# Kernel optimization log

Hardware: AMD Instinct MI355X
Metric: run time of the kernel (lower is better)

## Reference

```python
import math
import jax, jax.numpy as jnp
from jax import lax
import numpy as np

D_MODEL = 1024
BATCH = 4
SEQ = 4096
DEPTH = 2
DEC_BATCH = 8
DEC_SEQ = 64
PAST_LEN = 1024

CHUNK = 64
DA_HEADS = 4
DA_HEAD_DIM = 64
DA_VDIM = 2 * DA_HEAD_DIM
DA_WIDTH = DA_HEADS * DA_VDIM
ML_HEADS = 4
ML_HEAD_DIM = 64
ML_WIDTH = ML_HEADS * ML_HEAD_DIM
ML_CONV = 4
CM_GROUPS = 4
CM_WIDTH = 256
CM_GROUP_DIM = CM_WIDTH // CM_GROUPS
CM_CHUNK = 128
MIX_WIDTH = DA_WIDTH + ML_WIDTH + CM_WIDTH
SPLIT_SIZES = (DA_WIDTH, DA_WIDTH, DA_WIDTH, ML_WIDTH, ML_WIDTH, ML_WIDTH, ML_HEADS, ML_HEADS, CM_WIDTH, CM_WIDTH)
IN_WIDTH = sum(SPLIT_SIZES)
PEER_HEADS = 8
PEER_KEYS = 128
PEER_EXPERTS = PEER_KEYS * PEER_KEYS
PEER_QDIM = 256
PEER_HALF = PEER_QDIM // 2
PEER_TOPK = 16
PEER_BLOCK = 128
REL_BUCKETS = 32
REL_MAX_DIST = 128
QBLOCK = 128
EPS = 1e-6
NEG_INF = -1e30


def rmsnorm(x, g):
    xf = x.astype(jnp.float32)
    y = xf * lax.rsqrt(jnp.mean(xf * xf, axis=-1, keepdims=True) + EPS)
    return (y * g.astype(jnp.float32)).astype(x.dtype)


def split_proj(p):
    offs = [int(o) for o in np.cumsum(SPLIT_SIZES)[:-1]]
    return jnp.split(p, offs, axis=-1)


def rel_bucket(rel):
    half = REL_BUCKETS // 2
    max_exact = half // 2
    ret = jnp.where(rel > 0, half, 0)
    n = jnp.abs(rel)
    nf = jnp.maximum(n, 1).astype(jnp.float32)
    large = max_exact + (jnp.log(nf / max_exact) / math.log(REL_MAX_DIST / max_exact)
                         * (half - max_exact)).astype(jnp.int32)
    large = jnp.minimum(large, half - 1)
    return ret + jnp.where(n < max_exact, n, large)


def rel_bias(q_pos, k_pos, table):
    b = rel_bucket(k_pos[None, :] - q_pos[:, None])
    return jnp.transpose(table[b], (2, 0, 1)).astype(jnp.float32)


def diff_weights(q, k, bias, mask, lam):
    s = jnp.einsum('bqhcd,bkhcd->bhcqk', q, k).astype(jnp.float32) * (DA_HEAD_DIM ** -0.5)
    s = s + bias[None, :, None]
    if mask is not None:
        s = jnp.where(mask, s, NEG_INF)
    p = jax.nn.softmax(s, axis=-1)
    return p[:, :, 0] - lam * p[:, :, 1]


def diff_attention_prompt(q, k, v, rel_table, lam):
    B, S = q.shape[0], q.shape[1]
    nb = S // QBLOCK
    kk = k.reshape(B, S, DA_HEADS, 2, DA_HEAD_DIM)
    k_pos = jnp.arange(S)
    qb = jnp.moveaxis(q.reshape(B, nb, QBLOCK, DA_HEADS, 2, DA_HEAD_DIM), 1, 0)

    def block(args):
        qi, bi = args
        q_pos = bi * QBLOCK + jnp.arange(QBLOCK)
        mask = (k_pos[None, :] // CHUNK) <= (q_pos[:, None] // CHUNK)
        a = diff_weights(qi, kk, rel_bias(q_pos, k_pos, rel_table), mask, lam)
        return jnp.einsum('bhqk,bkhv->bqhv', a.astype(v.dtype), v)

    o = lax.map(block, (qb, jnp.arange(nb)))
    return jnp.moveaxis(o, 0, 1).reshape(B, S, DA_HEADS, DA_VDIM)


def diff_attention_step(q, k_all, v_all, rel_table, lam, past_len):
    B, L = q.shape[0], q.shape[1]
    K = k_all.shape[1]
    kk = k_all.reshape(B, K, DA_HEADS, 2, DA_HEAD_DIM)
    q_pos = past_len + jnp.arange(L)
    k_pos = jnp.arange(K)
    a = diff_weights(q, kk, rel_bias(q_pos, k_pos, rel_table), None, lam)
    return jnp.einsum('bhqk,bkhv->bqhv', a.astype(v_all.dtype), v_all)


def causal_conv(x, prev, w, b):
    L = x.shape[1]
    xp = jnp.concatenate([prev, x], axis=1)
    y = b
    for i in range(ML_CONV):
        y = y + xp[:, i:i + L] * w[i]
    return y, xp[:, xp.shape[1] - (ML_CONV - 1):]


def mlstm_chunk(state, inp):
    C, n, m = state
    q, k, v, ig, lf = inp
    L = q.shape[2]
    F = jnp.cumsum(lf, axis=-1)
    causal = jnp.tril(jnp.ones((L, L), dtype=bool))
    D = jnp.where(causal, F[..., :, None] - F[..., None, :] + ig[..., None, :], NEG_INF)
    inter = F + m[..., None]
    m_t = jnp.maximum(inter, jnp.max(D, axis=-1))
    Sw = jnp.einsum('bhtd,bhsd->bhts', q, k) * jnp.exp(D - m_t[..., None])
    iw = jnp.exp(inter - m_t)
    num = jnp.einsum('bhts,bhsv->bhtv', Sw, v) + iw[..., None] * jnp.einsum('bhtd,bhdv->bhtv', q, C)
    den = jnp.sum(Sw, axis=-1) + iw * jnp.einsum('bhtd,bhd->bht', q, n)
    h = num / jnp.maximum(jnp.abs(den), jnp.exp(-m_t))[..., None]
    FL = F[..., -1]
    tail = FL[..., None] - F + ig
    m_new = jnp.maximum(FL + m, jnp.max(tail, axis=-1))
    wc = jnp.exp(FL + m - m_new)
    ws = jnp.exp(tail - m_new[..., None])
    C_new = wc[..., None, None] * C + jnp.einsum('bhs,bhsd,bhsv->bhdv', ws, k, v)
    n_new = wc[..., None] * n + jnp.einsum('bhs,bhsd->bhd', ws, k)
    return (C_new, n_new, m_new), h


def peer(x2d, w_q, sub_keys, u_tab, v_tab):
    T = x2d.shape[0]
    Tp = ((T + PEER_BLOCK - 1) // PEER_BLOCK) * PEER_BLOCK
    xb = jnp.pad(x2d, ((0, Tp - T), (0, 0))).reshape(Tp // PEER_BLOCK, PEER_BLOCK, D_MODEL)
    keys = sub_keys.astype(jnp.float32)

    def block(xi):
        q = (xi @ w_q).astype(jnp.float32).reshape(PEER_BLOCK, PEER_HEADS, PEER_QDIM)
        q = q * lax.rsqrt(jnp.mean(q * q, axis=-1, keepdims=True) + EPS)
        q = q.reshape(PEER_BLOCK, PEER_HEADS, 2, PEER_HALF)
        s = jnp.einsum('thcd,hckd->thck', q, keys)
        v1, i1 = lax.top_k(s[:, :, 0], PEER_TOPK)
        v2, i2 = lax.top_k(s[:, :, 1], PEER_TOPK)
        cand = (v1[..., :, None] + v2[..., None, :]).reshape(PEER_BLOCK, PEER_HEADS, PEER_TOPK * PEER_TOPK)
        vs, ci = lax.top_k(cand, PEER_TOPK)
        e = (jnp.take_along_axis(i1, ci // PEER_TOPK, axis=-1) * PEER_KEYS
             + jnp.take_along_axis(i2, ci % PEER_TOPK, axis=-1))
        g = jax.nn.softmax(vs, axis=-1)
        act = jax.nn.gelu(jnp.einsum('thkd,td->thk', u_tab[e], xi).astype(jnp.float32), approximate=False)
        return jnp.einsum('thk,thkd->td', (g * act).astype(v_tab.dtype), v_tab[e])

    y = lax.map(block, xb).reshape(Tp, D_MODEL)
    return y[:T]


def layer(x, past, l, rel_table, norm1_g, w_in, da_lambda, da_subln_g, ml_conv_w, ml_conv_b,
          ml_wq, ml_wk, ml_gate_b, ml_norm_g, ml_skip, cm_norm_g, cm_ws, cm_b, w_out,
          norm2_g, peer_wq, peer_keys, peer_u, peer_v):
    B, L = x.shape[0], x.shape[1]
    f32 = jnp.float32
    lam_init = 0.8 - 0.6 * math.exp(-0.3 * l)
    xn = rmsnorm(x, norm1_g)
    qa, ka, va, mc, mv, mo, mi, mf, cu, cv = split_proj(xn @ w_in)

    q = qa.reshape(B, L, DA_HEADS, 2, DA_HEAD_DIM)
    k_rows = ka.reshape(B, L, DA_HEADS, 2 * DA_HEAD_DIM)
    v_rows = va.reshape(B, L, DA_HEADS, DA_VDIM)
    lp = da_lambda.astype(f32)
    lam = jnp.exp(jnp.sum(lp[0] * lp[1])) - jnp.exp(jnp.sum(lp[2] * lp[3])) + lam_init
    if past is None:
        o_da = diff_attention_prompt(q, k_rows, v_rows, rel_table, lam)
    else:
        past_k, past_v = past[0], past[1]
        k_all = jnp.concatenate([past_k, k_rows], axis=1)
        v_all = jnp.concatenate([past_v, v_rows], axis=1)
        o_da = diff_attention_step(q, k_all, v_all, rel_table, lam, past_k.shape[1])
    o_da = (rmsnorm(o_da, da_subln_g) * (1.0 - lam_init)).reshape(B, L, DA_WIDTH)

    prev = jnp.zeros((B, ML_CONV - 1, ML_WIDTH), x.dtype) if past is None else past[5]
    cc, conv_new = causal_conv(mc, prev, ml_conv_w, ml_conv_b)
    cc = jax.nn.silu(cc)
    cch = cc.reshape(B, L, ML_HEADS, ML_HEAD_DIM)
    qm = jnp.einsum('blhd,hde->bhle', cch, ml_wq).astype(f32)
    km = jnp.einsum('blhd,hde->bhle', cch, ml_wk).astype(f32) * (ML_HEAD_DIM ** -0.5)
    vm = jnp.transpose(mv.reshape(B, L, ML_HEADS, ML_HEAD_DIM), (0, 2, 1, 3)).astype(f32)
    ig = jnp.transpose((mi + ml_gate_b[0]).astype(f32), (0, 2, 1))
    lf = jax.nn.log_sigmoid(jnp.transpose((mf + ml_gate_b[1]).astype(f32), (0, 2, 1)))
    if past is None:
        nc = L // CHUNK
        state0 = (jnp.zeros((B, ML_HEADS, ML_HEAD_DIM, ML_HEAD_DIM), f32),
                  jnp.zeros((B, ML_HEADS, ML_HEAD_DIM), f32),
                  jnp.zeros((B, ML_HEADS), f32))

        def to_chunks(t):
            return jnp.moveaxis(t.reshape(t.shape[:2] + (nc, CHUNK) + t.shape[3:]), 2, 0)

        (C_new, n_new, m_new), hs = lax.scan(
            mlstm_chunk, state0,
            (to_chunks(qm), to_chunks(km), to_chunks(vm), to_chunks(ig), to_chunks(lf)))
        h = jnp.moveaxis(hs, 0, 2).reshape(B, ML_HEADS, L, ML_HEAD_DIM)
    else:
        (C_new, n_new, m_new), h = mlstm_chunk(
            (past[2].astype(f32), past[3].astype(f32), past[4].astype(f32)), (qm, km, vm, ig, lf))
    h = jnp.transpose(h, (0, 2, 1, 3))
    hn = rmsnorm(h, ml_norm_g.reshape(ML_HEADS, ML_HEAD_DIM)).reshape(B, L, ML_WIDTH).astype(x.dtype)
    o_ml = (hn + ml_skip * cc) * jax.nn.sigmoid(mo)

    u = jax.nn.gelu(cu, approximate=False)
    vcm = rmsnorm(jax.nn.gelu(cv, approximate=False), cm_norm_g)
    ws = cm_ws * jnp.tril(jnp.ones((CM_CHUNK, CM_CHUNK), cm_ws.dtype))
    vg = vcm.reshape(B, L, CM_GROUPS, CM_GROUP_DIM)
    if past is None:
        nchunk = L // CM_CHUNK
        vgc = vg.reshape(B, nchunk, CM_CHUNK, CM_GROUPS, CM_GROUP_DIM)
        mixed = jnp.einsum('gts,bnsgd->bntgd', ws, vgc) + cm_b.T[None, None, :, :, None]
        mixed = mixed.reshape(B, L, CM_WIDTH)
    else:
        mixed = jnp.einsum('gts,bsgd->btgd', ws[:, :L, :L], vg) + cm_b[:, :L].T[None, :, :, None]
        mixed = mixed.reshape(B, L, CM_WIDTH)
    o_cm = u * mixed

    x = x + jnp.concatenate([o_da, o_ml, o_cm], axis=-1) @ w_out
# ... rest of the reference not shown
```

## Files before the change

kernel.hip:

```cpp
#include <hip/hip_runtime.h>
#include <hip/hip_cooperative_groups.h>
#include <cstdio>
#include <cstdint>

namespace cg = cooperative_groups;

typedef unsigned short bf16_t;
typedef __attribute__((ext_vector_type(8))) __bf16 bf16x8;
typedef __attribute__((ext_vector_type(2))) __bf16 bf16x2;
typedef __attribute__((ext_vector_type(16))) float f32x16;
typedef __attribute__((ext_vector_type(2))) float f32x2;

#define D_MODEL 1024
#define NTOK 16896
#define NPROMPT 16384
#define SEQ 4096
#define NIN 2816
#define EPS 1e-6f
#define LOG2E 1.4426950408889634f
#define SKEYS 1088
#define NCU_UNITS 1056

constexpr size_t O_Y_P = 0;
constexpr size_t O_Y_S = O_Y_P + 16777216;
// ... 74 lines not shown
constexpr size_t WS_sc = al256(WS_qp + ((size_t)NTOK*2048*2));
constexpr size_t WS_eidx = al256(WS_sc + ((size_t)NTOK*2048*4));
constexpr size_t WS_egate = al256(WS_eidx + ((size_t)NTOK*128*4));
constexpr size_t WS_esu = al256(WS_egate + ((size_t)NTOK*128*4));
constexpr size_t WS_ssp = al256(WS_esu + ((size_t)NTOK*128*4));
constexpr size_t WS_END_PEER = al256(WS_ssp + ((size_t)NTOK*32*4));
constexpr size_t WS_NEED = WS_END_MIXER > WS_END_PEER ? WS_END_MIXER : WS_END_PEER;

struct Params {
  const float* in[30];
  float* out;
  char* ws;
  __device__ __forceinline__ const float* x_prompt() const { return in[0]; }
  __device__ __forceinline__ const float* x_sample() const { return in[1]; }
  __device__ __forceinline__ const float* cache_k() const { return in[2]; }
  __device__ __forceinline__ const float* cache_v() const { return in[3]; }
  __device__ __forceinline__ const float* w_in() const { return in[9]; }
  __device__ __forceinline__ const float* da_lambda() const { return in[10]; }
  __device__ __forceinline__ const float* rel_table() const { return in[12]; }
  __device__ __forceinline__ const float* w_out() const { return in[23]; }
  __device__ __forceinline__ const float* peer_wq() const { return in[25]; }
  __device__ __forceinline__ const float* peer_keys() const { return in[26]; }
  __device__ __forceinline__ const float* peer_u() const { return in[27]; }
  __device__ __forceinline__ const float* peer_v() const { return in[28]; }
  __device__ __forceinline__ const float* st_c() const { return reinterpret_cast<const float*>(ws + WS_sp) + SP_st_c; }
  __device__ __forceinline__ const float* st_n() const { return reinterpret_cast<const float*>(ws + WS_sp) + SP_st_n; }
  __device__ __forceinline__ const float* st_m() const { return reinterpret_cast<const float*>(ws + WS_sp) + SP_st_m; }
  __device__ __forceinline__ const float* st_conv() const { return reinterpret_cast<const float*>(ws + WS_sp) + SP_st_conv; }
  __device__ __forceinline__ const float* norm1_g() const { return reinterpret_cast<const float*>(ws + WS_sp) + SP_norm1_g; }
  __device__ __forceinline__ const float* da_subln_g() const { return reinterpret_cast<const float*>(ws + WS_sp) + SP_da_subln_g; }
  __device__ __forceinline__ const float* ml_conv_w() const { return reinterpret_cast<const float*>(ws + WS_sp) + SP_ml_conv_w; }
  __device__ __forceinline__ const float* ml_conv_b() const { return reinterpret_cast<const float*>(ws + WS_sp) + SP_ml_conv_b; }
  __device__ __forceinline__ const float* ml_wq() const { return reinterpret_cast<const float*>(ws + WS_sp) + SP_ml_wq; }
  __device__ __forceinline__ const float* ml_wk() const { return reinterpret_cast<const float*>(ws + WS_sp) + SP_ml_wk; }
  __device__ __forceinline__ const float* ml_gate_b() const { return reinterpret_cast<const float*>(ws + WS_sp) + SP_ml_gate_b; }
  __device__ __forceinline__ const float* ml_norm_g() const { return reinterpret_cast<const float*>(ws + WS_sp) + SP_ml_norm_g; }
  __device__ __forceinline__ const float* ml_skip() const { return reinterpret_cast<const float*>(ws + WS_sp) + SP_ml_skip; }
  __device__ __forceinline__ const float* cm_norm_g() const { return reinterpret_cast<const float*>(ws + WS_sp) + SP_cm_norm_g; }
  __device__ __forceinline__ const float* cm_ws() const { return reinterpret_cast<const float*>(ws + WS_sp) + SP_cm_ws; }
  __device__ __forceinline__ const float* cm_b() const { return reinterpret_cast<const float*>(ws + WS_sp) + SP_cm_b; }
  __device__ __forceinline__ const float* norm2_g() const { return reinterpret_cast<const float*>(ws + WS_sp) + SP_norm2_g; }
  __device__ __forceinline__ const float* final_g() const { return reinterpret_cast<const float*>(ws + WS_sp) + SP_final_g; }
  __device__ __forceinline__ float* lam() const { return reinterpret_cast<float*>(ws + WS_lam); }
  __device__ __forceinline__ float* lut() const { return reinterpret_cast<float*>(ws + WS_lut); }
  __device__ __forceinline__ float* sp() const { return reinterpret_cast<float*>(ws + WS_sp); }
  __device__ __forceinline__ bf16_t* wt_in() const { return reinterpret_cast<bf16_t*>(ws + WS_wt_in); }
  __device__ __forceinline__ float* wg() const { return reinterpret_cast<float*>(ws + WS_wg); }
  __device__ __forceinline__ bf16_t* wt_out() const { return reinterpret_cast<bf16_t*>(ws + WS_wt_out); }
  __device__ __forceinline__ bf16_t* wt_pq() const { return reinterpret_cast<bf16_t*>(ws + WS_wt_pq); }
  __device__ __forceinline__ bf16_t* keysb() const { return reinterpret_cast<bf16_t*>(ws + WS_keysb); }
  __device__ __forceinline__ unsigned char* ub8() const { return reinterpret_cast<unsigned char*>(ws + WS_ub8); }
  __device__ __forceinline__ unsigned char* vb8() const { return reinterpret_cast<unsigned char*>(ws + WS_vb8); }
  __device__ __forceinline__ float* us() const { return reinterpret_cast<float*>(ws + WS_us); }
  __device__ __forceinline__ float* vs() const { return reinterpret_cast<float*>(ws + WS_vs); }
  __device__ __forceinline__ bf16_t* Kbs() const { return reinterpret_cast<bf16_t*>(ws + WS_Kbs); }
  __device__ __forceinline__ bf16_t* Vts() const { return reinterpret_cast<bf16_t*>(ws + WS_Vts); }
  __device__ __forceinline__ float* x() const { return reinterpret_cast<float*>(ws + WS_x); }
  __device__ __forceinline__ bf16_t* xn() const { return reinterpret_cast<bf16_t*>(ws + WS_xn); }
  __device__ __forceinline__ bf16_t* Qb() const { return reinterpret_cast<bf16_t*>(ws + WS_Qb); }
  __device__ __forceinline__ bf16_t* Kb() const { return reinterpret_cast<bf16_t*>(ws + WS_Kb); }
  __device__ __forceinline__ bf16_t* Vt() const { return reinterpret_cast<bf16_t*>(ws + WS_Vt); }
  __device__ __forceinline__ float* P5() const { return reinterpret_cast<float*>(ws + WS_P5); }
  __device__ __forceinline__ float* ig() const { return reinterpret_cast<float*>(ws + WS_ig); }
  __device__ __forceinline__ float* lf() const { return reinterpret_cast<float*>(ws + WS_lf); }
  __device__ __forceinline__ float* Fc() const { return reinterpret_cast<float*>(ws + WS_Fc); }
  __device__ __forceinline__ float* cc() const { return reinterpret_cast<float*>(ws + WS_cc); }
  __device__ __forceinline__ float* qm() const { return reinterpret_cast<float*>(ws + WS_qm); }
  __device__ __forceinline__ float* km() const { return reinterpret_cast<float*>(ws + WS_km); }
  __device__ __forceinline__ float* mst() const { return reinterpret_cast<float*>(ws + WS_mst); }
  __device__ __forceinline__ float* mnx() const { return reinterpret_cast<float*>(ws + WS_mnx); }
  __device__ __forceinline__ float* wcs() const { return reinterpret_cast<float*>(ws + WS_wcs); }
  __device__ __forceinline__ float* FLs() const { return reinterpret_cast<float*>(ws + WS_FLs); }
  __device__ __forceinline__ float* mxt() const { return reinterpret_cast<float*>(ws + WS_mxt); }
  __device__ __forceinline__ float* U() const { return reinterpret_cast<float*>(ws + WS_U); }
  __device__ __forceinline__ float* un() const { return reinterpret_cast<float*>(ws + WS_un); }
  __device__ __forceinline__ float* Cst() const { return reinterpret_cast<float*>(ws + WS_Cst); }
  __device__ __forceinline__ float* nst() const { return reinterpret_cast<float*>(ws + WS_nst); }
  __device__ __forceinline__ bf16_t* qp() const { return reinterpret_cast<bf16_t*>(ws + WS_qp); }
  __device__ __forceinline__ float* sc() const { return reinterpret_cast<float*>(ws + WS_sc); }
  __device__ __forceinline__ int* eidx() const { return reinterpret_cast<int*>(ws + WS_eidx); }
  __device__ __forceinline__ float* egate() const { return reinterpret_cast<float*>(ws + WS_egate); }
  __device__ __forceinline__ float* esu() const { return reinterpret_cast<float*>(ws + WS_esu); }
  __device__ __forceinline__ float* ssp() const { return reinterpret_cast<float*>(ws + WS_ssp); }
};

__device__ __forceinline__ unsigned pack2(float a, float b) {
  f32x2 v = {a, b};
  bf16x2 r = __builtin_convertvector(v, bf16x2);
  return *reinterpret_cast<unsigned*>(&r);
}
__device__ __forceinline__ bf16_t f2bf(float a) { return (bf16_t)(pack2(a, 0.f) & 0xFFFFu); }
__device__ __forceinline__ float bf_lo(unsigned u) { return __uint_as_float(u << 16); }
__device__ __forceinline__ float bf_hi(unsigned u) { return __uint_as_float(u & 0xFFFF0000u); }
__device__ __forceinline__ float gelu_exact(float x) { return 0.5f * x * (1.f + erff(x * 0.70710678118654752f)); }
__device__ __forceinline__ float sigmoidf_(float x) { return 1.f / (1.f + __expf(-x)); }
template <int CTRL>
__device__ __forceinline__ float dpp_f(float v) {
  return __builtin_bit_cast(float, __builtin_amdgcn_update_dpp(0, __builtin_bit_cast(int, v), CTRL, 0xf, 0xf, true));
}
__device__ __forceinline__ float swap16_sum(float x) {
  auto s = __builtin_amdgcn_permlane16_swap(__float_as_uint(x), __float_as_uint(x), false, false);
  return __uint_as_float(s[0]) + __uint_as_float(s[1]);
}
__device__ __forceinline__ float swap32_sum(float x) {
  auto s = __builtin_amdgcn_permlane32_swap(__float_as_uint(x), __float_as_uint(x), false, false);
  return __uint_as_float(s[0]) + __uint_as_float(s[1]);
}
__device__ __forceinline__ float swap16_max(float x) {
  auto s = __builtin_amdgcn_permlane16_swap(__float_as_uint(x), __float_as_uint(x), false, false);
  return fmaxf(__uint_as_float(s[0]), __uint_as_float(s[1]));
}
__device__ __forceinline__ float swap32_max(float x) {
  auto s = __builtin_amdgcn_permlane32_swap(__float_as_uint(x), __float_as_uint(x), false, false);
  return fmaxf(__uint_as_float(s[0]), __uint_as_float(s[1]));
}
__device__ __forceinline__ float row16_sum(float v) {
  v += dpp_f<0xB1>(v); v += dpp_f<0x4E>(v); v += dpp_f<0x141>(v); v += dpp_f<0x140>(v);
  return v;
}
__device__ __forceinline__ float row16_max(float v) {
  v = fmaxf(v, dpp_f<0xB1>(v)); v = fmaxf(v, dpp_f<0x4E>(v)); v = fmaxf(v, dpp_f<0x141>(v)); v = fmaxf(v, dpp_f<0x140>(v));
  return v;
}
__device__ __forceinline__ float wave_sum(float v) { return swap32_sum(swap16_sum(row16_sum(v))); }
__device__ __forceinline__ float wave_max(float v) { return swap32_max(swap16_max(row16_max(v))); }
__device__ __forceinline__ const float* xrow_in(const Params& p, int l, int t) {
  if (l == 0) return (t < NPROMPT) ? p.x_prompt() + (size_t)t * D_MODEL : p.x_sample() + (size_t)(t - NPROMPT) * D_MODEL;
  return p.x() + (size_t)t * D_MODEL;
}
__device__ __forceinline__ bf16x8 as_bf16x8(uint4 v) { return *reinterpret_cast<bf16x8*>(&v); }

__device__ __forceinline__ int tid_opaque() { int t = threadIdx.x; asm volatile("" : "+v"(t)); return t; }
__device__ __forceinline__ int sgpr_opaque(int v) { asm volatile("" : "+s"(v)); return v; }
__device__ __forceinline__ int bid_opaque(int v) { asm volatile("" : "+s"(v)); __builtin_assume(v >= 0); __builtin_assume(v < 1024); return v; }
__device__ __forceinline__ int nblk_opaque(int v) { asm volatile("" : "+s"(v)); __builtin_assume(v >= 1); __builtin_assume(v <= 1024); return v; }
#define LAS __attribute__((address_space(3)))
#ifndef PROBE
#define PROBE 0
#endif
#define SMEM_BYTES 73728

__device__ __forceinline__ void transpose_tile(const float* __restrict__ src, int lds, bf16_t* __restrict__ dst, int K, int n0, int k0,
                               int gate_skip, float* tile  ) {
  const int tid = tid_opaque();
  const int c = tid & 63, r0 = tid >> 6;
  int n = n0 + c;
  int col = n + ((gate_skip && n >= 2304) ? 8 : 0);
#pragma unroll 4
  for (int j = 0; j < 16; ++j) {
    int r = r0 + 4 * j;
    tile[r * 65 + c] = src[(size_t)(k0 + r) * lds + col];
  }
  __syncthreads();
  const int nn = tid >> 2, kg = (tid & 3) * 16;
  unsigned w[8];
#pragma unroll
  for (int j = 0; j < 8; ++j) w[j] = pack2(tile[(kg + 2 * j) * 65 + nn], tile[(kg + 2 * j + 1) * 65 + nn]);
  uint4* d = reinterpret_cast<uint4*>(dst + (size_t)(n0 + nn) * K + k0 + kg);
  d[0] = make_uint4(w[0], w[1], w[2], w[3]);
  d[1] = make_uint4(w[4], w[5], w[6], w[7]);
  __syncthreads();
}

__device__ __forceinline__ int rel_bucket_dev(int rel) {
  int ret = rel > 0 ? 16 : 0;
  int n = rel < 0 ? -rel : rel;
// ... 110 lines not shown
    for (size_t i = gtid; i < 512; i += gsz) sp[SP_ml_conv_b + i] = p.in[14][i];
    for (size_t i = gtid; i < 32768; i += gsz) sp[SP_ml_wq + i] = p.in[15][i];
    for (size_t i = gtid; i < 32768; i += gsz) sp[SP_ml_wk + i] = p.in[16][i];
    for (size_t i = gtid; i < 16; i += gsz) sp[SP_ml_gate_b + i] = p.in[17][i];
    for (size_t i = gtid; i < 512; i += gsz) sp[SP_ml_norm_g + i] = p.in[18][i];
    for (size_t i = gtid; i < 512; i += gsz) sp[SP_ml_skip + i] = p.in[19][i];
    for (size_t i = gtid; i < 512; i += gsz) sp[SP_cm_norm_g + i] = p.in[20][i];
    for (size_t i = gtid; i < 131072; i += gsz) sp[SP_cm_ws + i] = p.in[21][i];
    for (size_t i = gtid; i < 1024; i += gsz) sp[SP_cm_b + i] = p.in[22][i];
    for (size_t i = gtid; i < 2048; i += gsz) sp[SP_norm2_g + i] = p.in[24][i];
    for (size_t i = gtid; i < 1024; i += gsz) sp[SP_final_g + i] = p.in[29][i];
  }
  if (bid == 0) {
    for (int i = tid; i < 4 * 256; i += 256) {
      int h = i >> 8, j = i & 255;
      int rel = j - 191; if (rel > 63) rel = 63;
      p.lut()[i] = p.rel_table()[rel_bucket_dev(rel) * 4 + h] * LOG2E;
    }
    if (tid < 2) {
      const float* lp = p.da_lambda() + tid * 256;
      float s01 = 0.f, s23 = 0.f;
      for (int d = 0; d < 64; ++d) { s01 += lp[d] * lp[64 + d]; s23 += lp[128 + d] * lp[192 + d]; }
      float lam_init = 0.8f - 0.6f * expf(-0.3f * (float)tid);
      p.lam()[tid] = expf(s01) - expf(s23) + lam_init;
    }
  }
}

template <int MODE>
__device__ __forceinline__ void ph_rmsnorm(const Params& p, int l, int bid, int nblk) {
  const int lane = tid_opaque() & 63, w = tid_opaque() >> 6;
  const float* g = (MODE == 0) ? p.norm1_g() + l * 1024 : (MODE == 1 ? p.norm2_g() + l * 1024 : p.final_g());
  float4 gv[4];
#pragma unroll
  for (int j = 0; j < 4; ++j) gv[j] = reinterpret_cast<const float4*>(g)[lane + 64 * j];
  for (int t = bid * 4 + w; t < NTOK; t += nblk * 4) {
    const float* xr = (MODE == 0) ? xrow_in(p, l, t) : p.x() + (size_t)t * 1024;
    float4 xv[4];
    float ss = 0.f;
#pragma unroll
    for (int j = 0; j < 4; ++j) {
      xv[j] = reinterpret_cast<const float4*>(xr)[lane + 64 * j];
      ss += xv[j].x * xv[j].x + xv[j].y * xv[j].y + xv[j].z * xv[j].z + xv[j].w * xv[j].w;
    }
    ss = wave_sum(ss);
    float r = rsqrtf(ss * (1.f / 1024.f) + EPS);
#pragma unroll
    for (int j = 0; j < 4; ++j) {
      xv[j].x *= r * gv[j].x; xv[j].y *= r * gv[j].y; xv[j].z *= r * gv[j].z; xv[j].w *= r * gv[j].w;
    }
    if (MODE == 2) {
      float* o = (t < NPROMPT) ? p.out + O_Y_P + (size_t)t * 1024 : p.out + O_Y_S + (size_t)(t - NPROMPT) * 1024;
#pragma unroll
      for (int j = 0; j < 4; ++j) reinterpret_cast<float4*>(o)[lane + 64 * j] = xv[j];
    } else {
      uint2* o = reinterpret_cast<uint2*>(p.xn() + (size_t)t * 1024);
#pragma unroll
      for (int j = 0; j < 4; ++j) o[lane + 64 * j] = make_uint2(pack2(xv[j].x, xv[j].y), pack2(xv[j].z, xv[j].w));
    }
    if (MODE == 0) {
      float pre[8];
#pragma unroll
      for (int i = 0; i < 8; ++i) {
        const float4* wr = reinterpret_cast<const float4*>(p.wg() + ((size_t)l * 8 + i) * 1024);
        float s = 0.f;
#pragma unroll
        for (int j = 0; j < 4; ++j) {
          float4 wv = wr[lane + 64 * j];
          s += xv[j].x * wv.x + xv[j].y * wv.y + xv[j].z * wv.z + xv[j].w * wv.w;
        }
        pre[i] = wave_sum(s);
      }
      if (lane < 4) {
        float a = pre[0]; a = lane == 1 ? pre[1] : a; a = lane == 2 ? pre[2] : a; a = lane == 3 ? pre[3] : a;
        float f = pre[4]; f = lane == 1 ? pre[5] : f; f = lane == 2 ? pre[6] : f; f = lane == 3 ? pre[7] : f;
        p.ig()[(size_t)t * 4 + lane] = a + p.ml_gate_b()[l * 8 + lane];
        float z = f + p.ml_gate_b()[l * 8 + 4 + lane];
        p.lf()[(size_t)t * 4 + lane] = fminf(z, 0.f) - log1pf(expf(-fabsf(z)));
      }
    }
  }
}

enum { EPI_WIN = 0, EPI_WOUT = 1, EPI_PQ = 2, EPI_SC = 3 };

template <int EPI>
__device__ __forceinline__ void gemm_store(const Params& p, int l, int t, int n, float v) {
  if (EPI == EPI_WOUT) {
    const float* xi = xrow_in(p, l, t);
    p.x()[(size_t)t * 1024 + n] = xi[n] + v;
  } else if (EPI == EPI_PQ) {
    p.qp()[(size_t)t * 2048 + n] = f2bf(v);
  } else if (EPI == EPI_SC) {
    p.sc()[(size_t)t * 2048 + n] = v;
  }
}

template <int EPI>
__device__ __forceinline__ void ph_gemm(const Params& p, int l, char* smem, int bid, int nblk) {
  constexpr int NT = (EPI == EPI_WIN) ? 22 : (EPI == EPI_WOUT ? 8 : 16);
  constexpr int MT = NTOK / 128;
  constexpr int K = (EPI == EPI_SC) ? 128 : 1024;
  constexpr int NK = K / 64;
  const bf16_t* A; int lda; const bf16_t* Bt; int ldb;
  if (EPI == EPI_WIN) { A = p.xn(); lda = 1024; Bt = p.wt_in() + (size_t)l * NIN * 1024; ldb = 1024; }
  else if (EPI == EPI_WOUT) { A = p.xn(); lda = 1024; Bt = p.wt_out() + (size_t)l * 1024 * 1024; ldb = 1024; }
  else if (EPI == EPI_PQ) { A = p.xn(); lda = 1024; Bt = p.wt_pq() + (size_t)l * 2048 * 1024; ldb = 1024; }
  else { A = p.qp(); lda = 2048; Bt = p.keysb() + (size_t)l * 16 * 128 * 128; ldb = 128; }

  const int tid = tid_opaque(), lane = tid & 63, w = tid >> 6;
  const int wm = w >> 1, wn = w & 1, lr = lane & 31, lh = lane >> 5;
  char* sA = smem;
  char* sB = smem + 32768;
  const int ld_c = tid & 7, ld_r = tid >> 3;

  const int nx = nblk >> 3;
  constexpr int FG = MT / 8, LR = MT % 8;
  for (int rnd = 0;; ++rnd) {
    const int q = (nblk & 7) ? rnd * nblk + bid : rnd * nblk + (bid & 7) * nx + (bid >> 3);
    if (q >= MT * NT) break;
    int mt, nt;
    if (q < FG * 8 * NT) { const int mg = q / (8 * NT), rem = q % (8 * NT); nt = rem >> 3; mt = mg * 8 + (rem & 7); }
    else { const int q2 = q - FG * 8 * NT; nt = q2 / (LR > 0 ? LR : 1); mt = FG * 8 + q2 % (LR > 0 ? LR : 1); }
    const bf16_t* Ag = A + (size_t)(mt * 128) * lda + ((EPI == EPI_SC) ? nt * 128 : 0);
    const bf16_t* Bg = Bt + (size_t)(nt * 128) * ldb;
    f32x16 acc[2][2];
#pragma unroll
    for (int i = 0; i < 2; ++i)
#pragma unroll
      for (int j = 0; j < 2; ++j)
#pragma unroll
        for (int r = 0; r < 16; ++r) acc[i][j][r] = 0.f;

    const int g_row = w * 32 + (lane >> 3);
    const int g_pc = lane & 7;
    const bf16_t* Ath = Ag + (size_t)g_row * lda;
    const bf16_t* Bth = Bg + (size_t)g_row * ldb;
#define GEMM_STAGE(KT, BUF)                                                                                          \
  _Pragma("unroll") for (int j = 0; j < 4; ++j) {                                                                    \
    const int row = g_row + 8 * j;                                                                                   \
    const int cch = g_pc ^ ((row >> 1) & 7);                                                                         \
    __builtin_amdgcn_global_load_lds((const unsigned*)(Ath + (size_t)(8 * j) * lda + (KT) * 64 + cch * 8),           \
                                     (LAS unsigned*)(sA + (BUF) * 16384 + (w * 4 + j) * 1024 + lane * 16), 16, 0, 0); \
    __builtin_amdgcn_global_load_lds((const unsigned*)(Bth + (size_t)(8 * j) * ldb + (KT) * 64 + cch * 8),           \
                                     (LAS unsigned*)(sB + (BUF) * 16384 + (w * 4 + j) * 1024 + lane * 16), 16, 0, 0); \
  }
    GEMM_STAGE(0, 0)
    __syncthreads();
    for (int kt = 0; kt < NK; ++kt) {
      const int buf = kt & 1;
      if (kt + 1 < NK) { GEMM_STAGE(kt + 1, buf ^ 1) }
      const char* cA = sA + buf * 16384;
      const char* cB = sB + buf * 16384;
#pragma unroll
      for (int ks = 0; ks < 4; ++ks) {
        bf16x8 af[2], bfr[2];
#pragma unroll
        for (int i = 0; i < 2; ++i) {
          int row = wm * 64 + i * 32 + lr; int pc = (ks * 2 + lh) ^ ((row >> 1) & 7);
          af[i] = as_bf16x8(*reinterpret_cast<const uint4*>(cA + row * 128 + pc * 16));
        }
#pragma unroll
        for (int j = 0; j < 2; ++j) {
          int row = wn * 64 + j * 32 + lr; int pc = (ks * 2 + lh) ^ ((row >> 1) & 7);
          bfr[j] = as_bf16x8(*reinterpret_cast<const uint4*>(cB + row * 128 + pc * 16));
        }
#pragma unroll
        for (int i = 0; i < 2; ++i)
#pragma unroll
          for (int j = 0; j < 2; ++j)
            acc[i][j] = __builtin_amdgcn_mfma_f32_32x32x16_bf16(af[i], bfr[j], acc[i][j], 0, 0, 0);
      }
      __syncthreads();
    }
    if (EPI == EPI_PQ) {
      int lane_q = lane; asm volatile("" : "+v"(lane_q));
      const int lr = lane_q & 31, lh = lane_q >> 5;
      char* sA2 = smem;
      char* sB2 = smem + 32768;
      const bf16_t* kg = p.keysb() + ((size_t)l * 16 + nt) * 128 * 128;
#pragma unroll
      for (int jj = 0; jj < 8; ++jj) {
        const int I = w * 8 + jj;
        const int row = I * 4 + (lane_q >> 4);
        const int cch = (lane_q & 15) ^ (row & 15);
        __builtin_amdgcn_global_load_lds((const unsigned*)(kg + (size_t)row * 128 + cch * 8),
                                         (LAS unsigned*)(sB2 + I * 1024 + lane_q * 16), 16, 0, 0);
      }
#pragma unroll
      for (int i = 0; i < 2; ++i) {
        float rs[16];
#pragma unroll
        for (int r = 0; r < 16; ++r) rs[r] = 0.f;
#pragma unroll
        for (int j = 0; j < 2; ++j) {
          const int n = wn * 64 + j * 32 + lr;
#pragma unroll
          for (int r = 0; r < 16; ++r) {
            const int row = wm * 64 + i * 32 + (r & 3) + 8 * (r >> 2) + 4 * lh;
            const float v = acc[i][j][r];
            rs[r] += v * v;
            *reinterpret_cast<bf16_t*>(sA2 + row * 256 + (((n >> 3) ^ (row & 15)) * 16) + (n & 7) * 2) = f2bf(v);
          }
        }
#pragma unroll
        for (int r = 0; r < 16; ++r) {
          const float s = swap16_sum(row16_sum(rs[r]));
          if (lr == 0) {
            const int t = mt * 128 + wm * 64 + i * 32 + (r & 3) + 8 * (r >> 2) + 4 * lh;
            p.ssp()[(size_t)t * 32 + nt * 2 + wn] = s;
          }
        }
      }
      __syncthreads();
      f32x16 sc2[2][2];
#pragma unroll
      for (int i = 0; i < 2; ++i)
#pragma unroll
        for (int j = 0; j < 2; ++j)
#pragma unroll
          for (int r = 0; r < 16; ++r) sc2[i][j][r] = 0.f;
#pragma unroll
      for (int ks = 0; ks < 8; ++ks) {
        bf16x8 af[2], bfr[2];
#pragma unroll
        for (int i = 0; i < 2; ++i) {
          const int row = wm * 64 + i * 32 + lr;
          af[i] = as_bf16x8(*reinterpret_cast<const uint4*>(sA2 + row * 256 + (((ks * 2 + lh) ^ (row & 15)) * 16)));
        }
#pragma unroll
        for (int j = 0; j < 2; ++j) {
          const int row = wn * 64 + j * 32 + lr;
          bfr[j] = as_bf16x8(*reinterpret_cast<const uint4*>(sB2 + row * 256 + (((ks * 2 + lh) ^ (row & 15)) * 16)));
        }
#pragma unroll
        for (int i = 0; i < 2; ++i)
#pragma unroll
          for (int j = 0; j < 2; ++j)
            sc2[i][j] = __builtin_amdgcn_mfma_f32_32x32x16_bf16(af[i], bfr[j], sc2[i][j], 0, 0, 0);
      }
#pragma unroll
      for (int i = 0; i < 2; ++i)
#pragma unroll
        for (int j = 0; j < 2; ++j)
#pragma unroll
          for (int r = 0; r < 16; ++r) {
            const int t = mt * 128 + wm * 64 + i * 32 + (r & 3) + 8 * (r >> 2) + 4 * lh;
            p.sc()[(size_t)t * 2048 + nt * 128 + wn * 64 + j * 32 + lr] = sc2[i][j][r];
          }
      __syncthreads();
    } else if (EPI != EPI_WIN) {
#pragma unroll
      for (int i = 0; i < 2; ++i)
#pragma unroll
        for (int j = 0; j < 2; ++j)
#pragma unroll
          for (int r = 0; r < 16; ++r) {
            int t = mt * 128 + wm * 64 + i * 32 + (r & 3) + 8 * (r >> 2) + 4 * lh;
            int n = nt * 128 + wn * 64 + j * 32 + lr;
            gemm_store<EPI>(p, l, t, n, acc[i][j][r]);
          }
    } else {
      const int seg = nt >> 2;
#pragma unroll
      for (int i = 0; i < 2; ++i)
#pragma unroll
        for (int j = 0; j < 2; ++j) {
          const int n = nt * 128 + wn * 64 + j * 32 + lr;
          if (nt < 4) {
#pragma unroll
            for (int r = 0; r < 16; ++r) {
              int t = mt * 128 + wm * 64 + i * 32 + (r & 3) + 8 * (r >> 2) + 4 * lh;
              p.Qb()[(size_t)t * 512 + n] = f2bf(acc[i][j][r] * (0.125f * LOG2E));
            }
          } else if (nt < 8) {
            const int n2 = n - 512;
#pragma unroll
            for (int r = 0; r < 16; ++r) {
              int t = mt * 128 + wm * 64 + i * 32 + (r & 3) + 8 * (r >> 2) + 4 * lh;
              float v = acc[i][j][r];
              if (t < NPROMPT) {
                p.out[O_K_P + (size_t)l * (4 * 4096 * 512) + (size_t)t * 512 + n2] = v;
                p.Kb()[(size_t)t * 512 + n2] = f2bf(v);
              } else {
                int ts = t - NPROMPT, b = ts >> 6, ii = ts & 63;
                p.out[O_K_S + (size_t)l * (8 * 64 * 512) + (size_t)ts * 512 + n2] = v;
                p.Kbs()[((size_t)(l * 8 + b) * SKEYS + 1024 + ii) * 512 + n2] = f2bf(v);
              }
            }
          } else if (nt < 12) {
            const int n2 = n - 1024, h = n2 >> 7, dv = n2 & 127;
#pragma unroll
            for (int rg = 0; rg < 4; ++rg) {
              int tb = mt * 128 + wm * 64 + i * 32 + 8 * rg + 4 * lh;
              float v0 = acc[i][j][rg * 4 + 0], v1 = acc[i][j][rg * 4 + 1], v2 = acc[i][j][rg * 4 + 2], v3 = acc[i][j][rg * 4 + 3];
              uint2 pk = make_uint2(pack2(v0, v1), pack2(v2, v3));
              int posblk = 2 * lh + (rg & 1);
              if (tb < NPROMPT) {
                float* o = p.out + O_V_P + (size_t)l * (4 * 4096 * 512) + (size_t)tb * 512 + n2;
                o[0] = v0; o[512] = v1; o[1024] = v2; o[1536] = v3;
                int b = tb >> 12, s = tb & 4095;
                int pos = (s & ~15) + posblk * 4;
                *reinterpret_cast<uint2*>(p.Vt() + ((size_t)(b * 4 + h) * 128 + dv) * SEQ + pos) = pk;
              } else {
                int ts = tb - NPROMPT, b = ts >> 6, ii = ts & 63;
                float* o = p.out + O_V_S + (size_t)l * (8 * 64 * 512) + (size_t)ts * 512 + n2;
                o[0] = v0; o[512] = v1; o[1024] = v2; o[1536] = v3;
                int pos = 1024 + (ii & ~15) + posblk * 4;
                *reinterpret_cast<uint2*>(p.Vts() + ((size_t)((l * 8 + b) * 4 + h) * 128 + dv) * SKEYS + pos) = pk;
              }
            }
          } else {
            const int n2 = n - 1536;
            const bool act = (n >= 2304);
#pragma unroll
            for (int r = 0; r < 16; ++r) {
              int t = mt * 128 + wm * 64 + i * 32 + (r & 3) + 8 * (r >> 2) + 4 * lh;
              float v = acc[i][j][r];
              if (act) v = gelu_exact(v);
              p.P5()[(size_t)t * 1280 + n2] = v;
            }
          }
        }
      (void)seg;
    }
  }
}

__device__ __forceinline__ void ph_attn(const Params& p, int l, char* smem, int bid, int nblk) {
  const int tid = tid_opaque(), lane = tid & 63, w = tid >> 6;
  const int c = w >> 1, qhalf = w & 1, lr = lane & 31, lh = lane >> 5;
  float* sLut = reinterpret_cast<float*>(smem + 65536);
// ... 460 lines not shown
      float4 k4 = *reinterpret_cast<const float4*>(p.ml_skip() + l * 256 + ch);
      float4 c4 = *reinterpret_cast<const float4*>(p.cc() + tg * 256 + ch);
      float4 o4 = *reinterpret_cast<const float4*>(p.P5() + tg * 1280 + 512 + ch);
      float r0 = (hv[0] * rn * g4.x + k4.x * c4.x) * sigmoidf_(o4.x);
      float r1 = (hv[1] * rn * g4.y + k4.y * c4.y) * sigmoidf_(o4.y);
      float r2 = (hv[2] * rn * g4.z + k4.z * c4.z) * sigmoidf_(o4.z);
      float r3 = (hv[3] * rn * g4.w + k4.w * c4.w) * sigmoidf_(o4.w);
      *reinterpret_cast<uint2*>(p.xn() + tg * 1024 + 512 + ch) = make_uint2(pack2(r0, r1), pack2(r2, r3));
    }
  }
}

__device__ __forceinline__ void ph_cmlp(const Params& p, int l, char* smem, int bid, int nblk) {
  const int tid = tid_opaque(), lane = tid & 63, w = tid >> 6;
  float* s_vg = reinterpret_cast<float*>(smem);
  float* s_ws = s_vg + 128 * 64;
  float* s_r = s_ws + 128 * 33;
  for (int u = bid; u < 544; u += nblk) {
    const int g = u & 3, ci = u >> 2;
    const bool samp = ci >= 128;
    const int L = samp ? 64 : 128;
    const int token0 = samp ? NPROMPT + (ci - 128) * 64 : ci * 128;
    __syncthreads();
    for (int r = w; r < L; r += 4) {
      float4 v = *reinterpret_cast<const float4*>(p.P5() + (size_t)(token0 + r) * 1280 + 1024 + lane * 4);
      float ss = v.x * v.x + v.y * v.y + v.z * v.z + v.w * v.w;
      ss = wave_sum(ss);
      if (lane == 0) s_r[r] = rsqrtf(ss * (1.f / 256.f) + EPS);
    }
    __syncthreads();
    for (int i = tid; i < L * 16; i += 256) {
      int s = i >> 4, d4 = (i & 15) * 4;
      float4 v = *reinterpret_cast<const float4*>(p.P5() + (size_t)(token0 + s) * 1280 + 1024 + g * 64 + d4);
      float4 gn = *reinterpret_cast<const float4*>(p.cm_norm_g() + l * 256 + g * 64 + d4);
      float r = s_r[s];
      float4 o = make_float4(v.x * r * gn.x, v.y * r * gn.y, v.z * r * gn.z, v.w * r * gn.w);
      *reinterpret_cast<float4*>(s_vg + s * 64 + d4) = o;
      if (samp) {
        int ts = token0 - NPROMPT + s;
        *reinterpret_cast<float4*>(p.out + O_CMV_S + (size_t)l * (512 * 256) + (size_t)ts * 256 + g * 64 + d4) = o;
      }
    }
    const int rtA = (w < 2) ? 3 : 2, rtB = (w < 2) ? 0 : 1, ct = w & 1;
    const int nrt = L >> 5;
    f32x16 accA, accB; zero16(accA); zero16(accB);
    const float* wsg = p.cm_ws() + (size_t)(l * 4 + g) * 128 * 128;
    for (int s0 = 0; s0 < L; s0 += 32) {
      __syncthreads();
      for (int i = tid; i < L * 32; i += 256) {
        int t = i >> 5, ss = i & 31;
        s_ws[t * 33 + ss] = (s0 + ss <= t) ? wsg[t * 128 + s0 + ss] : 0.f;
      }
      __syncthreads();
      const int c = s0 >> 5;
      if (rtA < nrt && c <= rtA) mfma32_f32<32>(accA, s_ws + rtA * 32 * 33, 33, 1, s_vg + s0 * 64 + ct * 32, 64, 1, lane);
      if (rtB < nrt && c <= rtB) mfma32_f32<32>(accB, s_ws + rtB * 32 * 33, 33, 1, s_vg + s0 * 64 + ct * 32, 64, 1, lane);
    }
    __syncthreads();
#pragma unroll
    for (int r = 0; r < 16; ++r) {
      const int tr = (r & 3) + 8 * (r >> 2) + 4 * (lane >> 5);
      if (rtA < nrt) s_vg[(rtA * 32 + tr) * 64 + ct * 32 + (lane & 31)] = accA[r];
      if (rtB < nrt) s_vg[(rtB * 32 + tr) * 64 + ct * 32 + (lane & 31)] = accB[r];
    }
    __syncthreads();
    {
      const int ty = tid >> 4, tx = tid & 15;
      if (ty * 8 < L) {
#pragma unroll
        for (int i = 0; i < 8; ++i) {
          const int t = ty * 8 + i;
          const float bb = p.cm_b()[(l * 4 + g) * 128 + t];
          const size_t tg = (size_t)(token0 + t);
          float4 a4 = *reinterpret_cast<const float4*>(s_vg + t * 64 + tx * 4);
          float4 u4 = *reinterpret_cast<const float4*>(p.P5() + tg * 1280 + 768 + g * 64 + tx * 4);
          *reinterpret_cast<uint2*>(p.xn() + tg * 1024 + 768 + g * 64 + tx * 4) =
              make_uint2(pack2(u4.x * (a4.x + bb), u4.y * (a4.y + bb)), pack2(u4.z * (a4.z + bb), u4.w * (a4.w + bb)));
        }
      }
    }
  }
}

__device__ __forceinline__ int mono_key(float v) { int b = __float_as_int(v); return b ^ ((b >> 31) & 0x7FFFFFFF); }
__device__ __forceinline__ float mono_val(int k) { int b = k ^ ((k >> 31) & 0x7FFFFFFF); return __int_as_float(b); }

__device__ __forceinline__ int med3i(int a, int b, int c) { return max(min(a, b), min(max(a, b), c)); }
#define INS16(L, kv)                                                          \
  {                                                                           \
    const int _v = (kv);                                                      \
    _Pragma("unroll") for (int _j = 15; _j >= 1; --_j) L[_j] = med3i(L[_j - 1], L[_j], _v); \
    L[0] = max(L[0], _v);                                                     \
  }

__device__ __forceinline__ void ph_topk(const Params& p, int l, char* smem, int bid, int nblk) {
  const int tid = tid_opaque(), lane = tid & 63, w = tid >> 6;
  float* s_tile = reinterpret_cast<float*>(smem) + w * (64 * 33);
  int* s_list = reinterpret_cast<int*>(smem + 4 * 64 * 33 * 4) + w * (2 * 16 * 64);
  float* s_ss = reinterpret_cast<float*>(smem + 4 * 64 * 33 * 4 + 4 * 2 * 16 * 64 * 4) + w * 64;
  for (int u = bid * 4 + w; u < 264 * 8; u += nblk * 4) {
    const int tg = u >> 3, h = u & 7;
    const int t0 = tg * 64;
    {
      const float4 pp = *reinterpret_cast<const float4*>(p.ssp() + (size_t)(t0 + lane) * 32 + h * 4);
      s_ss[lane] = pp.x + pp.y + pp.z + pp.w;
    }
    int L1[16], L2[16];
#pragma unroll
    for (int j = 0; j < 16; ++j) { L1[j] = (int)0x80000000; L2[j] = (int)0x80000000; }
#pragma unroll
    for (int c = 0; c < 2; ++c) {
#pragma unroll 1
      for (int ps = 0; ps < 4; ++ps) {
        const float* src = p.sc() + (size_t)t0 * 2048 + h * 256 + c * 128 + ps * 32;
#pragma unroll
        for (int j = 0; j < 8; ++j) {
          int tt = (lane >> 3) + 8 * j, f4 = lane & 7;
          float4 v = *reinterpret_cast<const float4*>(src + (size_t)tt * 2048 + f4 * 4);
          float* d = s_tile + tt * 33 + f4 * 4;
          d[0] = v.x; d[1] = v.y; d[2] = v.z; d[3] = v.w;
        }
#pragma unroll 4
        for (int s = 0; s < 32; ++s) {
          float v = s_tile[lane * 33 + s];
          int key = (mono_key(v) & ~127) | (127 - (ps * 32 + s));
          if (c == 0) INS16(L1, key) else INS16(L2, key)
        }
      }
    }
#pragma unroll
    for (int j = 0; j < 16; ++j) { s_list[(0 * 16 + j) * 64 + lane] = 127 - (L1[j] & 127); s_list[(1 * 16 + j) * 64 + lane] = 127 - (L2[j] & 127); }
    float v1[16], v2[16];
#pragma unroll
    for (int j = 0; j < 16; ++j) { v1[j] = mono_val(L1[j] & ~127); v2[j] = mono_val(L2[j] & ~127); }
    int LC[16];
#pragma unroll
    for (int j = 0; j < 16; ++j) LC[j] = (int)0x80000000;
#pragma unroll
    for (int i = 0; i < 16; ++i)
#pragma unroll
      for (int j = 0; j < 16; ++j)
        if ((i + 1) * (j + 1) <= 16) {
          int key = (mono_key(v1[i] + v2[j]) & ~255) | (255 - (i * 16 + j));
          INS16(LC, key)
        }
    const float scale = rsqrtf(s_ss[lane] * (1.f / 256.f) + EPS);
    float vs[16]; float den = 0.f;
    const float top = mono_val(LC[0] & ~255);
#pragma unroll
    for (int k = 0; k < 16; ++k) { vs[k] = __expf((mono_val(LC[k] & ~255) - top) * scale); den += vs[k]; }
    const float inv = 1.f / den;
    const size_t ob = (size_t)(t0 + lane) * 128 + h * 16;
#pragma unroll
    for (int k4 = 0; k4 < 4; ++k4) {
      int ee[4]; float gg[4], su[4];
#pragma unroll
      for (int q = 0; q < 4; ++q) {
        int k = k4 * 4 + q;
        int ci = 255 - (LC[k] & 255);
        int i1 = s_list[(0 * 16 + (ci >> 4)) * 64 + lane];
        int i2 = s_list[(1 * 16 + (ci & 15)) * 64 + lane];
        ee[q] = i1 * 128 + i2;
        gg[q] = vs[k] * inv * p.vs()[l * 16384 + ee[q]];
        su[q] = p.us()[l * 16384 + ee[q]];
      }
      *reinterpret_cast<int4*>(p.eidx() + ob + k4 * 4) = make_int4(ee[0], ee[1], ee[2], ee[3]);
      *reinterpret_cast<float4*>(p.egate() + ob + k4 * 4) = make_float4(gg[0], gg[1], gg[2], gg[3]);
      *reinterpret_cast<float4*>(p.esu() + ob + k4 * 4) = make_float4(su[0], su[1], su[2], su[3]);
    }
  }
}

__device__ __forceinline__ float dot16_fp8(const float* xf, uint4 u) {
  f32x2 a0 = __builtin_amdgcn_cvt_pk_f32_fp8(u.x, false), a1 = __builtin_amdgcn_cvt_pk_f32_fp8(u.x, true);
  f32x2 a2 = __builtin_amdgcn_cvt_pk_f32_fp8(u.y, false), a3 = __builtin_amdgcn_cvt_pk_f32_fp8(u.y, true);
  f32x2 a4 = __builtin_amdgcn_cvt_pk_f32_fp8(u.z, false), a5 = __builtin_amdgcn_cvt_pk_f32_fp8(u.z, true);
  f32x2 a6 = __builtin_amdgcn_cvt_pk_f32_fp8(u.w, false), a7 = __builtin_amdgcn_cvt_pk_f32_fp8(u.w, true);
  float s0 = xf[0] * a0.x, s1 = xf[1] * a0.y;
  s0 = fmaf(xf[2], a1.x, s0); s1 = fmaf(xf[3], a1.y, s1);
  s0 = fmaf(xf[4], a2.x, s0); s1 = fmaf(xf[5], a2.y, s1);
  s0 = fmaf(xf[6], a3.x, s0); s1 = fmaf(xf[7], a3.y, s1);
  s0 = fmaf(xf[8], a4.x, s0); s1 = fmaf(xf[9], a4.y, s1);
  s0 = fmaf(xf[10], a5.x, s0); s1 = fmaf(xf[11], a5.y, s1);
  s0 = fmaf(xf[12], a6.x, s0); s1 = fmaf(xf[13], a6.y, s1);
  s0 = fmaf(xf[14], a7.x, s0); s1 = fmaf(xf[15], a7.y, s1);
  return s0 + s1;
}
__device__ __forceinline__ void axpy16_fp8(float* y, float wgt, uint4 v) {
  f32x2 a0 = __builtin_amdgcn_cvt_pk_f32_fp8(v.x, false), a1 = __builtin_amdgcn_cvt_pk_f32_fp8(v.x, true);
  f32x2 a2 = __builtin_amdgcn_cvt_pk_f32_fp8(v.y, false), a3 = __builtin_amdgcn_cvt_pk_f32_fp8(v.y, true);
  f32x2 a4 = __builtin_amdgcn_cvt_pk_f32_fp8(v.z, false), a5 = __builtin_amdgcn_cvt_pk_f32_fp8(v.z, true);
  f32x2 a6 = __builtin_amdgcn_cvt_pk_f32_fp8(v.w, false), a7 = __builtin_amdgcn_cvt_pk_f32_fp8(v.w, true);
  y[0] = fmaf(wgt, a0.x, y[0]); y[1] = fmaf(wgt, a0.y, y[1]); y[2] = fmaf(wgt, a1.x, y[2]); y[3] = fmaf(wgt, a1.y, y[3]);
  y[4] = fmaf(wgt, a2.x, y[4]); y[5] = fmaf(wgt, a2.y, y[5]); y[6] = fmaf(wgt, a3.x, y[6]); y[7] = fmaf(wgt, a3.y, y[7]);
  y[8] = fmaf(wgt, a4.x, y[8]); y[9] = fmaf(wgt, a4.y, y[9]); y[10] = fmaf(wgt, a5.x, y[10]); y[11] = fmaf(wgt, a5.y, y[11]);
  y[12] = fmaf(wgt, a6.x, y[12]); y[13] = fmaf(wgt, a6.y, y[13]); y[14] = fmaf(wgt, a7.x, y[14]); y[15] = fmaf(wgt, a7.y, y[15]);
}

template <bool DRY>
__device__ __forceinline__ void ph_gather(const Params& p, int l, int bid, int nblk) {
  const int lane = tid_opaque() & 63, w = tid_opaque() >> 6;
  const unsigned char* u8 = p.ub8() + (size_t)l * 16384 * 1024;
  const unsigned char* v8 = p.vb8() + (size_t)l * 16384 * 1024;
  const unsigned loff = (unsigned)lane * 16u;
  for (int t = bid * 4 + w; t < NTOK; t += nblk * 4) {
    float xf[16];
    {
      const uint4 xa = *reinterpret_cast<const uint4*>(p.xn() + (size_t)t * 1024 + lane * 16);
      const uint4 xb = *reinterpret_cast<const uint4*>(p.xn() + (size_t)t * 1024 + lane * 16 + 8);
      xf[0] = bf_lo(xa.x); xf[1] = bf_hi(xa.x); xf[2] = bf_lo(xa.y); xf[3] = bf_hi(xa.y);
      xf[4] = bf_lo(xa.z); xf[5] = bf_hi(xa.z); xf[6] = bf_lo(xa.w); xf[7] = bf_hi(xa.w);
// ... 533 lines not shown
```

Measured before the change: 3.000 ms.

## Fuse partial top-16 selection into score GEMM epilogue, shrinking score writeback

The PEER score GEMM epilogue now stages each 128x128 tile in LDS and has each thread pick the top-16 keys from a 64-wide half-row. Only these packed index/value keys go to global memory, replacing the full fp32 score tile. The top-k phase then merges two precomputed 16-lists per sub-key group instead of re-reading all scores through LDS. This cuts global traffic for the score matrix, at the cost of extra LDS staging, syncs and serial insertion work inside the GEMM blocks.

```diff
diff --git a/kernel.hip b/kernel.hip
--- a/kernel.hip
+++ b/kernel.hip
@@ -180,6 +180,7 @@
   __device__ __forceinline__ float* egate() const { return reinterpret_cast<float*>(ws + WS_egate); }
   __device__ __forceinline__ float* esu() const { return reinterpret_cast<float*>(ws + WS_esu); }
   __device__ __forceinline__ float* ssp() const { return reinterpret_cast<float*>(ws + WS_ssp); }
+  __device__ __forceinline__ int* tl() const { return reinterpret_cast<int*>(ws + WS_sc); }
 };
 
 __device__ __forceinline__ unsigned pack2(float a, float b) {
@@ -456,6 +457,18 @@
   }
 }
 
+__device__ __forceinline__ int mono_key(float v) { int b = __float_as_int(v); return b ^ ((b >> 31) & 0x7FFFFFFF); }
+__device__ __forceinline__ float mono_val(int k) { int b = k ^ ((k >> 31) & 0x7FFFFFFF); return __int_as_float(b); }
+
+__device__ __forceinline__ int med3i(int a, int b, int c) { return max(min(a, b), min(max(a, b), c)); }
+#define INS16(L, kv)                                                          \
+  {                                                                           \
+    const int _v = (kv);                                                      \
+    _Pragma("unroll") for (int _j = 15; _j >= 1; --_j) L[_j] = med3i(L[_j - 1], L[_j], _v); \
+    L[0] = max(L[0], _v);                                                     \
+  }
+
+
 enum { EPI_WIN = 0, EPI_WOUT = 1, EPI_PQ = 2, EPI_SC = 3 };
 
 template <int EPI>
@@ -613,15 +626,34 @@
           for (int j = 0; j < 2; ++j)
             sc2[i][j] = __builtin_amdgcn_mfma_f32_32x32x16_bf16(af[i], bfr[j], sc2[i][j], 0, 0, 0);
       }
+      __syncthreads();
+      float* sS = reinterpret_cast<float*>(smem);
 #pragma unroll
       for (int i = 0; i < 2; ++i)
 #pragma unroll
         for (int j = 0; j < 2; ++j)
 #pragma unroll
           for (int r = 0; r < 16; ++r) {
-            const int t = mt * 128 + wm * 64 + i * 32 + (r & 3) + 8 * (r >> 2) + 4 * lh;
-            p.sc()[(size_t)t * 2048 + nt * 128 + wn * 64 + j * 32 + lr] = sc2[i][j][r];
+            const int row = wm * 64 + i * 32 + (r & 3) + 8 * (r >> 2) + 4 * lh;
+            sS[row * 129 + wn * 64 + j * 32 + lr] = sc2[i][j][r];
           }
+      __syncthreads();
+      {
+        int tq = tid; asm volatile("" : "+v"(tq));
+        const int tk = tq & 127, hl = tq >> 7;
+        int L[16];
+#pragma unroll
+        for (int j = 0; j < 16; ++j) L[j] = (int)0x80000000;
+        const float* srow = sS + tk * 129 + hl * 64;
+#pragma unroll 4
+        for (int s = 0; s < 64; ++s) {
+          const int key = (mono_key(srow[s]) & ~127) | (127 - (hl * 64 + s));
+          INS16(L, key)
+        }
+        int4* dst = reinterpret_cast<int4*>(p.tl() + (((size_t)(mt * 128 + tk) * 16 + nt) * 2 + hl) * 16);
+        dst[0] = make_int4(L[0], L[1], L[2], L[3]); dst[1] = make_int4(L[4], L[5], L[6], L[7]);
+        dst[2] = make_int4(L[8], L[9], L[10], L[11]); dst[3] = make_int4(L[12], L[13], L[14], L[15]);
+      }
       __syncthreads();
     } else if (EPI != EPI_WIN) {
 #pragma unroll
@@ -1248,17 +1280,6 @@
   }
 }
 
-__device__ __forceinline__ int mono_key(float v) { int b = __float_as_int(v); return b ^ ((b >> 31) & 0x7FFFFFFF); }
-__device__ __forceinline__ float mono_val(int k) { int b = k ^ ((k >> 31) & 0x7FFFFFFF); return __int_as_float(b); }
-
-__device__ __forceinline__ int med3i(int a, int b, int c) { return max(min(a, b), min(max(a, b), c)); }
-#define INS16(L, kv)                                                          \
-  {                                                                           \
-    const int _v = (kv);                                                      \
-    _Pragma("unroll") for (int _j = 15; _j >= 1; --_j) L[_j] = med3i(L[_j - 1], L[_j], _v); \
-    L[0] = max(L[0], _v);                                                     \
-  }
-
 __device__ __forceinline__ void ph_topk(const Params& p, int l, char* smem, int bid, int nblk) {
   const int tid = tid_opaque(), lane = tid & 63, w = tid >> 6;
   float* s_tile = reinterpret_cast<float*>(smem) + w * (64 * 33);
@@ -1276,23 +1297,18 @@
     for (int j = 0; j < 16; ++j) { L1[j] = (int)0x80000000; L2[j] = (int)0x80000000; }
 #pragma unroll
     for (int c = 0; c < 2; ++c) {
-#pragma unroll 1
-      for (int ps = 0; ps < 4; ++ps) {
-        const float* src = p.sc() + (size_t)t0 * 2048 + h * 256 + c * 128 + ps * 32;
-#pragma unroll
-        for (int j = 0; j < 8; ++j) {
-          int tt = (lane >> 3) + 8 * j, f4 = lane & 7;
-          float4 v = *reinterpret_cast<const float4*>(src + (size_t)tt * 2048 + f4 * 4);
-          float* d = s_tile + tt * 33 + f4 * 4;
-          d[0] = v.x; d[1] = v.y; d[2] = v.z; d[3] = v.w;
-        }
-#pragma unroll 4
-        for (int s = 0; s < 32; ++s) {
-          float v = s_tile[lane * 33 + s];
-          int key = (mono_key(v) & ~127) | (127 - (ps * 32 + s));
-          if (c == 0) INS16(L1, key) else INS16(L2, key)
-        }
-      }
+      const int4* la = reinterpret_cast<const int4*>(p.tl() + (((size_t)(t0 + lane) * 16 + h * 2 + c) * 2) * 16);
+      int A[16], B[16];
+#pragma unroll
+      for (int q = 0; q < 4; ++q) {
+        const int4 a = la[q], b = la[4 + q];
+        A[4 * q] = a.x; A[4 * q + 1] = a.y; A[4 * q + 2] = a.z; A[4 * q + 3] = a.w;
+        B[4 * q] = b.x; B[4 * q + 1] = b.y; B[4 * q + 2] = b.z; B[4 * q + 3] = b.w;
+      }
+#pragma unroll
+      for (int j = 0; j < 16; ++j) INS16(A, B[j])
+#pragma unroll
+      for (int j = 0; j < 16; ++j) { if (c == 0) L1[j] = A[j]; else L2[j] = A[j]; }
     }
 #pragma unroll
     for (int j = 0; j < 16; ++j) { s_list[(0 * 16 + j) * 64 + lane] = 127 - (L1[j] & 127); s_list[(1 * 16 + j) * 64 + lane] = 127 - (L2[j] & 127); }
```

Result: no change. 2.970 ms (-1.0%).
